# Kernel optimization log

Measured on AMD Instinct MI355X. Metric: run time of the kernel, lower is better.

The kernel has to match this reference:

```python
"""One inference step of a 1-layer hybrid streaming encoder (Hymba-style parallel head groups).

Each layer: h = RMSNorm_pre(x); one combined input projection whose columns are partitioned into
  group A: forgetting attention (FoX), 8 heads x 64, q/k/v + per-head forget-gate logit + SiLU gate path (512)
  group B: differential attention, 4 heads, q/k halves 2x64, values 128, + SiLU gate path (512)
branch outputs (each multiplied by SiLU of its gate path) are concatenated (1024) -> one output projection
-> RMSNorm_post -> added to residual. FoX heads are per-frame causal with the cumulative log-forget bias;
diff heads are chunk-causal (CHUNK=64 block-causal mask) with a T5 relative-position bias table shared by all layers.

Inputs:
  x_prompt (BATCH, SEQ, D_MODEL), x_sample (DEC_BATCH, DEC_SEQ, D_MODEL)
  cache_fox_k, cache_fox_v  (DEPTH, DEC_BATCH, PAST_LEN, FOX_HEADS, FOX_HD)
  cache_fox_logf            (DEPTH, DEC_BATCH, PAST_LEN, FOX_HEADS)
  cache_diff_k              (DEPTH, DEC_BATCH, PAST_LEN, DIFF_HEADS, 2*DIFF_HD)   [k1 | k2]
  cache_diff_v              (DEPTH, DEC_BATCH, PAST_LEN, DIFF_HEADS, 2*DIFF_HD)
  weights (per layer, leading DEPTH axis) and rel_bias (NUM_BUCKETS, DIFF_HEADS) shared across layers.
Output tuple:
  (y_prompt (BATCH,SEQ,D), y_sample (DEC_BATCH,DEC_SEQ,D),
   fox_k_prompt, fox_v_prompt (DEPTH,BATCH,SEQ,FOX_HEADS,FOX_HD), fox_logf_prompt (DEPTH,BATCH,SEQ,FOX_HEADS),
   diff_k_prompt, diff_v_prompt (DEPTH,BATCH,SEQ,DIFF_HEADS,2*DIFF_HD),
   fox_k_sample, fox_v_sample (DEPTH,DEC_BATCH,DEC_SEQ,FOX_HEADS,FOX_HD), fox_logf_sample (DEPTH,DEC_BATCH,DEC_SEQ,FOX_HEADS),
   diff_k_sample, diff_v_sample (DEPTH,DEC_BATCH,DEC_SEQ,DIFF_HEADS,2*DIFF_HD))
"""
import math
import jax, jax.numpy as jnp
from jax import lax
import numpy as np

D_MODEL = 1024
BATCH = 1
SEQ = 16384
DEPTH = 1
DEC_BATCH = 32
DEC_SEQ = 64
PAST_LEN = 4096

CHUNK = 64
QBLOCK = 128
MIX_WIDTH = D_MODEL
FOX_HEADS = 8
FOX_HD = MIX_WIDTH // 2 // FOX_HEADS
FOX_W = FOX_HEADS * FOX_HD
DIFF_HEADS = 4
DIFF_HD = MIX_WIDTH // 2 // (2 * DIFF_HEADS)
DIFF_W = DIFF_HEADS * 2 * DIFF_HD
NUM_BUCKETS = 32
MAX_DISTANCE = 128
EPS = 1e-6
NEG_INF = -1e30
IN_SPLITS = (FOX_W, FOX_W, FOX_W, FOX_HEADS, FOX_W, DIFF_W, DIFF_W, DIFF_W, DIFF_W)
IN_COLS = sum(IN_SPLITS)
SPLIT_POINTS = [int(c) for c in np.cumsum(IN_SPLITS)[:-1]]


def rmsnorm(x, g):
    xf = x.astype(jnp.float32)
    y = xf * lax.rsqrt(jnp.mean(xf * xf, axis=-1, keepdims=True) + EPS)
    return (y * g.astype(jnp.float32)).astype(x.dtype)


def t5_bucket(rel):
    """T5 bidirectional bucket of rel = key_pos - query_pos (int32)."""
    half = NUM_BUCKETS // 2
    max_exact = half // 2
    ret = jnp.where(rel > 0, half, 0)
    n = jnp.abs(rel)
    nf = jnp.maximum(n, 1).astype(jnp.float32)
    large = max_exact + (jnp.log(nf / max_exact) / math.log(MAX_DISTANCE / max_exact)
                         * (half - max_exact)).astype(jnp.int32)
    large = jnp.minimum(large, half - 1)
    return ret + jnp.where(n < max_exact, n, large)


def _to_blocks(a, qb):
    b, sq = a.shape[:2]
    a = a.reshape((b, sq // qb, qb) + a.shape[2:])
    return jnp.moveaxis(a, 1, 0)


def _from_blocks(a):
    a = jnp.moveaxis(a, 0, 1)
    return a.reshape((a.shape[0], a.shape[1] * a.shape[2]) + a.shape[3:])


def fox_attention(q, k, v, cum_q, cum_k, q_pos, k_pos):
    """Forgetting attention. q (B,Sq,H,dh); k,v (B,Sk,H,dh); cum_* = cumulative log-forget (B,S,H) f32.
    logit[t,s] = q_t.k_s/sqrt(dh) + cum[t] - cum[s], mask s <= t (per-frame causal)."""
    qb = min(QBLOCK, q.shape[1])
    scale = FOX_HD ** -0.5
    cum_kT = jnp.swapaxes(cum_k, 1, 2)

    def block(args):
        qi, ci, pi = args
        s = jnp.einsum('bqhd,bkhd->bhqk', qi, k).astype(jnp.float32) * scale
        s = s + jnp.swapaxes(ci, 1, 2)[..., :, None] - cum_kT[..., None, :]
        s = jnp.where(k_pos[None, :] <= pi[:, None], s, NEG_INF)
        p = jax.nn.softmax(s, axis=-1).astype(v.dtype)
        return jnp.einsum('bhqk,bkhd->bqhd', p, v)

    out = lax.map(block, (_to_blocks(q, qb), _to_blocks(cum_q, qb), q_pos.reshape(-1, qb)))
    return _from_blocks(out)


def diff_attention(q1, q2, k1, k2, v, lam, rel_bias, q_pos, k_pos):
    """Differential attention: (softmax(q1k1+b) - lam*softmax(q2k2+b)) v, chunk-causal mask.
    q* (B,Sq,H,dh); k* (B,Sk,H,dh); v (B,Sk,H,2dh); rel_bias (NUM_BUCKETS,H)."""
    qb = min(QBLOCK, q1.shape[1])
    scale = DIFF_HD ** -0.5
    k_chunk = k_pos // CHUNK

    def block(args):
        q1i, q2i, pi = args
        bias = jnp.moveaxis(rel_bias[t5_bucket(k_pos[None, :] - pi[:, None])], -1, 0).astype(jnp.float32)
        mask = k_chunk[None, :] <= (pi // CHUNK)[:, None]

        def probs(qi, ki):
            s = jnp.einsum('bqhd,bkhd->bhqk', qi, ki).astype(jnp.float32) * scale + bias
            return jax.nn.softmax(jnp.where(mask, s, NEG_INF), axis=-1)

        p = probs(q1i, k1) - lam * probs(q2i, k2)
        return jnp.einsum('bhqk,bkhd->bqhd', p.astype(v.dtype), v)

    out = lax.map(block, (_to_blocks(q1, qb), _to_blocks(q2, qb), q_pos.reshape(-1, qb)))
    return _from_blocks(out)


def mixer_layer(x, past, g_pre, w_in, b_f, lq1, lk1, lq2, lk2, subln_g, w_out, g_post, rel_bias, layer_idx):
    """x (B,S,D); past = None or (fox_k, fox_v, fox_logf, diff_k, diff_v) cached rows of P earlier frames."""
    b, s, _ = x.shape
    h = rmsnorm(x, g_pre)
    proj = jnp.einsum('bsd,dc->bsc', h, w_in)
    fq, fk, fv, ff, fg, dq, dk, dv, dg = jnp.split(proj, SPLIT_POINTS, axis=-1)
    fq = fq.reshape(b, s, FOX_HEADS, FOX_HD)
    fk = fk.reshape(b, s, FOX_HEADS, FOX_HD)
    fv = fv.reshape(b, s, FOX_HEADS, FOX_HD)
    logf = jax.nn.log_sigmoid(ff.astype(jnp.float32) + b_f.astype(jnp.float32))
    dq = dq.reshape(b, s, DIFF_HEADS, 2 * DIFF_HD)
    dk = dk.reshape(b, s, DIFF_HEADS, 2 * DIFF_HD)
    dv = dv.reshape(b, s, DIFF_HEADS, 2 * DIFF_HD)
    new_rows = (fk, fv, logf.astype(x.dtype), dk, dv)

    if past is None:
        p_len = 0
        fk_all, fv_all, logf_all, dk_all, dv_all = fk, fv, logf, dk, dv
    else:
        pk, pv, plogf, pdk, pdv = past
        p_len = pk.shape[1]
        fk_all = jnp.concatenate([pk.astype(fk.dtype), fk], axis=1)
        fv_all = jnp.concatenate([pv.astype(fv.dtype), fv], axis=1)
        logf_all = jnp.concatenate([plogf.astype(jnp.float32), logf], axis=1)
        dk_all = jnp.concatenate([pdk.astype(dk.dtype), dk], axis=1)
        dv_all = jnp.concatenate([pdv.astype(dv.dtype), dv], axis=1)
    k_pos = jnp.arange(p_len + s, dtype=jnp.int32)
    q_pos = k_pos[p_len:]

    cum = jnp.cumsum(logf_all, axis=1)
    fox_o = fox_attention(fq, fk_all, fv_all, cum[:, p_len:], cum, q_pos, k_pos).reshape(b, s, FOX_W)

    lam_init = 0.8 - 0.6 * math.exp(-0.3 * layer_idx)
    lam = (jnp.exp(jnp.sum(lq1.astype(jnp.float32) * lk1.astype(jnp.float32)))
           - jnp.exp(jnp.sum(lq2.astype(jnp.float32) * lk2.astype(jnp.float32))) + lam_init)
    diff_o = diff_attention(dq[..., :DIFF_HD], dq[..., DIFF_HD:], dk_all[..., :DIFF_HD], dk_all[..., DIFF_HD:],
                            dv_all, lam, rel_bias, q_pos, k_pos)
    diff_o = (rmsnorm(diff_o, subln_g) * (1.0 - lam_init)).reshape(b, s, DIFF_W)

    mixed = jnp.concatenate([fox_o * jax.nn.silu(fg), diff_o * jax.nn.silu(dg)], axis=-1)
    out = jnp.einsum('bsc,cd->bsd', mixed, w_out)
    return x + rmsnorm(out, g_post), new_rows


def setup_inputs(seed: int = 0) -> dict:
    key = jax.random.key(seed)
    ks = jax.random.split(key, 20)
    f32 = jnp.float32
    cache_shape_f = (DEPTH, DEC_BATCH, PAST_LEN, FOX_HEADS, FOX_HD)
    cache_shape_d = (DEPTH, DEC_BATCH, PAST_LEN, DIFF_HEADS, 2 * DIFF_HD)
    return {
        "x_prompt": jax.random.normal(ks[0], (BATCH, SEQ, D_MODEL), f32),
        "x_sample": jax.random.normal(ks[1], (DEC_BATCH, DEC_SEQ, D_MODEL), f32),
        "cache_fox_k": jax.random.normal(ks[2], cache_shape_f, f32),
        "cache_fox_v": jax.random.normal(ks[3], cache_shape_f, f32),
        "cache_fox_logf": jax.nn.log_sigmoid(3.0 + jax.random.normal(ks[4], (DEPTH, DEC_BATCH, PAST_LEN, FOX_HEADS), f32)),
        "cache_diff_k": jax.random.normal(ks[5], cache_shape_d, f32),
        "cache_diff_v": jax.random.normal(ks[6], cache_shape_d, f32),
        "norm_pre_g": 1.0 + 0.02 * jax.random.normal(ks[7], (DEPTH, D_MODEL), f32),
        "w_in": jax.random.normal(ks[8], (DEPTH, D_MODEL, IN_COLS), f32) * D_MODEL ** -0.5,
        "forget_bias": 3.0 + 0.1 * jax.random.normal(ks[9], (DEPTH, FOX_HEADS), f32),
        "lambda_q1": 0.1 * jax.random.normal(ks[10], (DEPTH, DIFF_HD), f32),
        "lambda_k1": 0.1 * jax.random.normal(ks[11], (DEPTH, DIFF_HD), f32),
        "lambda_q2": 0.1 * jax.random.normal(ks[12], (DEPTH, DIFF_HD), f32),
        "lambda_k2": 0.1 * jax.random.normal(ks[13], (DEPTH, DIFF_HD), f32),
        "subln_g": 1.0 + 0.02 * jax.random.normal(ks[14], (DEPTH, 2 * DIFF_HD), f32),
        "w_out": jax.random.normal(ks[15], (DEPTH, MIX_WIDTH, D_MODEL), f32) * MIX_WIDTH ** -0.5,
        "norm_post_g": 1.0 + 0.02 * jax.random.normal(ks[16], (DEPTH, D_MODEL), f32),
        "rel_bias": 0.5 * jax.random.normal(ks[17], (NUM_BUCKETS, DIFF_HEADS), f32),
    }


def reference(x_prompt, x_sample, cache_fox_k, cache_fox_v, cache_fox_logf, cache_diff_k, cache_diff_v,
              norm_pre_g, w_in, forget_bias, lambda_q1, lambda_k1, lambda_q2, lambda_k2, subln_g, w_out,
              norm_post_g, rel_bias):
    y_p = x_prompt
    y_s = x_sample
    rows_p = []
    rows_s = []
    for l in range(DEPTH):
        params = (norm_pre_g[l], w_in[l], forget_bias[l], lambda_q1[l], lambda_k1[l], lambda_q2[l],
                  lambda_k2[l], subln_g[l], w_out[l], norm_post_g[l], rel_bias)
        y_p, new_p = mixer_layer(y_p, None, *params, l)
        past = (cache_fox_k[l], cache_fox_v[l], cache_fox_logf[l], cache_diff_k[l], cache_diff_v[l])
        y_s, new_s = mixer_layer(y_s, past, *params, l)
        rows_p.append(new_p)
        rows_s.append(new_s)
    fox_k_p = jnp.stack([r[0] for r in rows_p], axis=0)
    fox_v_p = jnp.stack([r[1] for r in rows_p], axis=0)
    fox_logf_p = jnp.stack([r[2] for r in rows_p], axis=0)
    diff_k_p = jnp.stack([r[3] for r in rows_p], axis=0)
    diff_v_p = jnp.stack([r[4] for r in rows_p], axis=0)
    fox_k_s = jnp.stack([r[0] for r in rows_s], axis=0)
    fox_v_s = jnp.stack([r[1] for r in rows_s], axis=0)
    fox_logf_s = jnp.stack([r[2] for r in rows_s], axis=0)
    diff_k_s = jnp.stack([r[3] for r in rows_s], axis=0)
    diff_v_s = jnp.stack([r[4] for r in rows_s], axis=0)
    return (y_p, y_s, fox_k_p, fox_v_p, fox_logf_p, diff_k_p, diff_v_p,
            fox_k_s, fox_v_s, fox_logf_s, diff_k_s, diff_v_s)
```

## Files before the change

### kernel.hip

```cpp
#include <hip/hip_runtime.h>
#include <cstdio>
#include <cstdint>
#define GAS __attribute__((address_space(1)))
#define LAS __attribute__((address_space(3)))
namespace pg8 {
#define PG8_LAS __attribute__((address_space(3)))
typedef unsigned short bf16_t;
typedef short bf16x8 __attribute__((ext_vector_type(8)));
typedef float f32x4 __attribute__((ext_vector_type(4)));
typedef unsigned u32x4 __attribute__((ext_vector_type(4)));
constexpr int BM = 256, BK = 64, HALF = 128, HTB = HALF * BK * 2  , STAGE_BYTES = 8 * HTB, NXCD = 8, WGM = 8;

__host__ __device__ __forceinline__ int lds_byte(int r, int c) { const int st = (r >> 4) * 2 + (c >> 5), rr = r & 15, cc = c & 31, ob = rr * 64 + cc * 2; return st * 1024 + (ob ^ (((ob >> 9) & 1) << 5)); }
__host__ __device__ __forceinline__ void stage_rc(int b, int& R, int& C) { const int st = b / 1024, sb = b % 1024, swz = sb ^ (((sb >> 9) & 1) << 5); R = (st >> 1) * 16 + swz / 64; C = (st & 1) * 32 + (swz % 64) / 2; }
__host__ __device__ __forceinline__ int perm32(int rho) { const int n = rho >> 4, i = rho & 15; return 8 * (i >> 2) + 4 * n + (i & 3); }

struct Unit { int pm, pn; };
struct Gemm { const bf16_t* A; const bf16_t* Bt; int M, N, K; };

struct StaticOrder {
    int nM, nN, nwg, G, c;
    __host__ __device__ void init(int M, int N, int G_, int c_) { nM = M / BM; nN = N / BM; nwg = nM * nN; G = G_; c = c_; }
    __host__ __device__ bool next(int i, Unit& u) const {
        const long L = (long)i * G + c; if (L >= nwg) return false;
// ... 220 lines not shown
#define XB_TOP      3328
#define XB_TOPGEN   3392
#define XCD_BAR_WORDS 3456
#define XB_SPIN_CAP (1u << 18)

__device__ __forceinline__ unsigned xb_ld(unsigned* p)              { return __hip_atomic_load(p, __ATOMIC_RELAXED, __HIP_MEMORY_SCOPE_AGENT); }
__device__ __forceinline__ unsigned xb_add(unsigned* p, unsigned v) { return __hip_atomic_fetch_add(p, v, __ATOMIC_RELAXED, __HIP_MEMORY_SCOPE_AGENT); }
__device__ __forceinline__ unsigned xb_xcc_id() { return (unsigned)__builtin_amdgcn_s_getreg((3 << 11) | 20) & 0xFu; }
#define XB_SPIN(cond, bar) do { unsigned _sp = 0; while (cond) { __builtin_amdgcn_s_sleep(1); \
    if ((++_sp & 255u) == 0u) { if (xb_ld(&(bar)[XB_TMO])) break; if (_sp > XB_SPIN_CAP) { atomicAdd(&(bar)[XB_TMO], 1u); break; } } } } while (0)

struct XcdBarrier {
    unsigned* bar; unsigned x;
    volatile LAS unsigned* st;
};

__device__ __forceinline__ XcdBarrier xcd_barrier_post(unsigned* bar, volatile LAS unsigned* st) {
    XcdBarrier b; b.bar = bar; b.x = xb_xcc_id(); b.st = st;
    if (threadIdx.x == 0) (void)xb_add(&bar[XB_XCNT(b.x)], 1u);
    return b;
}
__device__ __forceinline__ void xcd_barrier_complete(unsigned* bar, unsigned x, unsigned& nloc, unsigned& nx) {
    const unsigned G = gridDim.x * gridDim.y * gridDim.z;
    unsigned sum, cnt, mine, sp = 0u;
    for (;;) {
        sum = 0u; cnt = 0u; mine = 0u;
#pragma unroll
        for (unsigned j = 0; j < 16; ++j) { const unsigned c = xb_ld(&bar[XB_XCNT(j)]); sum += c; cnt += (c > 0u) ? 1u : 0u; mine = (j == x) ? c : mine; }
        if (sum == G) break;
        __builtin_amdgcn_s_sleep(1);
        if ((++sp & 255u) == 0u) { if (xb_ld(&bar[XB_TMO])) break; if (sp > XB_SPIN_CAP) { atomicAdd(&bar[XB_TMO], 1u); break; } }
    }
    nloc = mine > 0u ? mine : 1u; nx = cnt > 0u ? cnt : 1u;
}

__device__ __forceinline__ void xcd_barrier(const XcdBarrier& b) {
    asm volatile("s_waitcnt vmcnt(0)" ::: "memory");
    __syncthreads();
    if (threadIdx.x == 0) {
        unsigned* bar = b.bar;
        __builtin_amdgcn_s_waitcnt(0);
        unsigned nloc = b.st[0], nx = b.st[1];
        if (nloc == 0u) { xcd_barrier_complete(bar, b.x, nloc, nx); b.st[0] = nloc; b.st[1] = nx; }
        const unsigned old = xb_add(&bar[XB_XSUB(b.x)], 1u);
        const unsigned gen = old / nloc;
        if (old + 1u == (gen + 1u) * nloc) {
            __builtin_amdgcn_fence(__ATOMIC_RELEASE, "agent");
            asm volatile("s_waitcnt vmcnt(0)" ::: "memory");
            const unsigned og = xb_add(&bar[XB_TOP], 1u);
            const unsigned tg = og / nx;
            if (og + 1u == (tg + 1u) * nx) xb_add(&bar[XB_TOPGEN], 1u);
            else XB_SPIN(xb_ld(&bar[XB_TOPGEN]) == tg, bar);
            __builtin_amdgcn_fence(__ATOMIC_ACQUIRE, "agent");
            xb_add(&bar[XB_XGEN(b.x)], 1u);
            asm volatile("s_waitcnt vmcnt(0)" ::: "memory");
        } else {
            XB_SPIN(xb_ld(&bar[XB_XGEN(b.x)]) == gen, bar);
            __builtin_amdgcn_fence(__ATOMIC_ACQUIRE, "agent");
            asm volatile("s_waitcnt vmcnt(0)" ::: "memory");
        }
    }
    __syncthreads();
}

constexpr int NWAVES = 8;
#ifndef LBW
#define LBW 2
#endif
constexpr int D = 1024, NP = 16384, NS = 2048, MT = NP + NS;
constexpr int PAST = 4096, NB = 32;
constexpr int WIN_LD = 4104;
constexpr float EPSN = 1e-6f;
constexpr float LOG2E = 1.4426950408889634f;
constexpr float C2 = 0.125f * LOG2E;
constexpr float NEGBIG = -1e30f;
constexpr float SKIP_THR = 48.0f;
constexpr float RESC_THR = 8.0f;
constexpr size_t O_FKP = 18874368, O_FVP = 27262976, O_LFP = 35651584, O_DKP = 35782656, O_DVP = 44171264, O_FKS = 52559872, O_FVS = 53608448, O_LFS = 54657024, O_DKS = 54673408, O_DVS = 55721984, O_TOTAL = 56770560;
constexpr size_t MiB = 1u << 20;
constexpr size_t WS_CTL = 0, CTL_ZERO_BYTES = 65536;
constexpr size_t WS_WTIN = 2 * MiB, WS_WTOUT = 10 * MiB, WS_LCUM = 12 * MiB, WS_TTOT = 13 * MiB, WS_LC = 14 * MiB, WS_TC = 18 * MiB, WS_SS = 19 * MiB;
constexpr size_t WS_H = 32 * MiB;
constexpr size_t WS_SEG = 68 * MiB, SEG_BYTES = 18 * MiB;
constexpr size_t WS_STASH = 212 * MiB;
constexpr size_t WS_OUTF = 244 * MiB;
constexpr size_t WS_END = 316 * MiB;
constexpr int CW_BAR = 4096;
constexpr int CW_Q0 = 64, CW_Q1 = 128, CW_Q2 = 192, CW_Q3 = 256;
constexpr int CW_NRM = 512;
constexpr int RING_BYTES = 131072;
constexpr int MISC_OFF = RING_BYTES;
constexpr int LDS_BYTES = 147456;

typedef unsigned short bf16;
typedef unsigned v4u __attribute__((ext_vector_type(4)));
typedef float f32x4 __attribute__((ext_vector_type(4)));
typedef float f32x16 __attribute__((ext_vector_type(16)));
typedef short bf16x8 __attribute__((ext_vector_type(8)));
typedef short s16x4 __attribute__((ext_vector_type(4)));
typedef short v4i16_t __attribute__((ext_vector_type(4)));
#define LDS_WAIT() asm volatile("s_waitcnt lgkmcnt(0)" ::: "memory")

__device__ __forceinline__ unsigned f2bf(float f) { unsigned u = __builtin_bit_cast(unsigned, f); return (u + 0x7fffu + ((u >> 16) & 1u)) >> 16; }
typedef float f32x2_t __attribute__((ext_vector_type(2))); typedef __bf16 bf16x2_t __attribute__((ext_vector_type(2)));
__device__ __forceinline__ unsigned pk2(float lo, float hi) { f32x2_t v = {lo, hi}; bf16x2_t b = __builtin_convertvector(v, bf16x2_t); return __builtin_bit_cast(unsigned, b); }
__device__ __forceinline__ float bf2f(unsigned short b) { return __builtin_bit_cast(float, (unsigned)b << 16); }
__device__ __forceinline__ float wave_sum(float v) {
#pragma unroll
    for (int o = 1; o < 64; o <<= 1) v += __shfl_xor(v, o);
    return v;
}
__device__ __forceinline__ unsigned ldu(const unsigned* p) { return __hip_atomic_load(p, __ATOMIC_RELAXED, __HIP_MEMORY_SCOPE_AGENT); }
__device__ __forceinline__ int crow(int r, int hi) { return (r & 3) + 8 * (r >> 2) + 4 * hi; }

struct Args {
    const float* x_p; const float* x_s; const float* ck; const float* cv; const float* clf; const float* cdk; const float* cdv;
    const float* g_pre; const float* w_in; const float* b_f; const float* lq1; const float* lk1; const float* lq2; const float* lk2;
    const float* subln; const float* w_out; const float* g_post; const float* relb;
    float* out; unsigned char* ws;
};

__device__ __forceinline__ void p0_transpose_item(const float* W, int ldw, int K, int nblk, int split, int skip, bf16* WT, LAS float* scr, int item, int lane) {
    const int kb = item / nblk, nb = item % nblk, k0 = 64 * kb, n0 = 32 * nb, w0 = n0 + (n0 >= split ? skip : 0);
#pragma unroll 8
    for (int i = 0; i < 32; ++i) { const int kk = 2 * i + (lane >> 5); scr[kk * 33 + (lane & 31)] = W[(size_t)(k0 + kk) * ldw + w0 + (lane & 31)]; }
    LDS_WAIT(); asm volatile("" ::: "memory");
    const int c = lane & 7;
#pragma unroll
    for (int j = 0; j < 4; ++j) { const int n = (lane >> 3) + 8 * j; const LAS float* s = scr + (8 * c) * 33 + n;
        v4u o; o.x = pk2(s[0 * 33], s[1 * 33]); o.y = pk2(s[2 * 33], s[3 * 33]); o.z = pk2(s[4 * 33], s[5 * 33]); o.w = pk2(s[6 * 33], s[7 * 33]);
        *(v4u*)(WT + (size_t)(n0 + n) * K + k0 + 8 * c) = o; }
    LDS_WAIT(); asm volatile("" ::: "memory");
}

__device__ __forceinline__ void p0_prologue(const Args& A, LAS unsigned char* lds, int vcu, int G) {
    const int tid = threadIdx.x, lane = tid & 63, wave = __builtin_amdgcn_readfirstlane(tid >> 6);
    const int gw = vcu * NWAVES + wave, NGW = G * NWAVES;
    {
        LAS float* scr = (LAS float*)(lds + wave * 16384);
        bf16* WTin = (bf16*)(A.ws + WS_WTIN); bf16* WTout = (bf16*)(A.ws + WS_WTOUT);
        constexpr int I_IN = (D / 64) * (4096 / 32), I_OUT = (D / 64) * (D / 32);
        for (int it = gw; it < I_IN + I_OUT; it += NGW) {
            if (it < I_IN) p0_transpose_item(A.w_in, WIN_LD, D, 4096 / 32, 1536, 8, WTin, scr, it, lane);
            else p0_transpose_item(A.w_out, D, D, D / 32, 1 << 30, 0, WTout, scr, it - I_IN, lane);
        }
    }
    {
        float* LC = (float*)(A.ws + WS_LC); float* TC = (float*)(A.ws + WS_TC);
        for (int ch = gw; ch < NB * 64; ch += NGW) {
            const float* src = A.clf + (size_t)ch * 512 + lane * 8;
            f32x4 a = *(const f32x4*)src, b = *(const f32x4*)(src + 4);
            float v[8] = {a[0], a[1], a[2], a[3], b[0], b[1], b[2], b[3]};
#pragma unroll
            for (int o = 1; o < 64; o <<= 1) {
#pragma unroll
                for (int j = 0; j < 8; ++j) { const float t = __shfl_up(v[j], o); if (lane >= o) v[j] += t; }
            }
            float* dst = LC + (size_t)ch * 512 + lane * 8;
            *(f32x4*)dst = (f32x4){v[0], v[1], v[2], v[3]}; *(f32x4*)(dst + 4) = (f32x4){v[4], v[5], v[6], v[7]};
            if (lane == 63) { float* t = TC + (size_t)ch * 8; *(f32x4*)t = (f32x4){v[0], v[1], v[2], v[3]}; *(f32x4*)(t + 4) = (f32x4){v[4], v[5], v[6], v[7]}; }
        }
    }
    __syncthreads();
    {
        LAS float* wff = (LAS float*)lds;
        LAS float* lfb = (LAS float*)(lds + 32768);
        for (int i = tid; i < 1024 * 8; i += 512) wff[i] = A.w_in[(size_t)(i >> 3) * WIN_LD + 1536 + (i & 7)];
        __syncthreads();
        bf16* H = (bf16*)(A.ws + WS_H); float* LCUM = (float*)(A.ws + WS_LCUM); float* TTOT = (float*)(A.ws + WS_TTOT);
        f32x4 g[4];
#pragma unroll
        for (int j = 0; j < 4; ++j) g[j] = *(const f32x4*)(A.g_pre + 4 * lane + 256 * j);
        const float bfv = A.b_f[lane & 7];
        for (int blk = vcu; blk < MT / 64; blk += G) {
            for (int i = 0; i < 8; ++i) {
                const int rl = wave * 8 + i, row = blk * 64 + rl;
                const float* xr = (row < NP) ? (A.x_p + (size_t)row * D) : (A.x_s + (size_t)(row - NP) * D);
                f32x4 v[4]; float s = 0.f;
#pragma unroll
                for (int j = 0; j < 4; ++j) { v[j] = *(const f32x4*)(xr + 4 * lane + 256 * j); s += (v[j][0] * v[j][0] + v[j][1] * v[j][1]) + (v[j][2] * v[j][2] + v[j][3] * v[j][3]); }
                const float rstd = 1.0f / sqrtf(wave_sum(s) * (1.0f / D) + EPSN);
                float ff[8] = {0.f, 0.f, 0.f, 0.f, 0.f, 0.f, 0.f, 0.f};
                unsigned long long* o8 = (unsigned long long*)(H + (size_t)row * D) + lane;
#pragma unroll
                for (int j = 0; j < 4; ++j) {
                    const f32x4 hv = v[j] * rstd * g[j];
                    o8[64 * j] = (unsigned long long)pk2(hv[0], hv[1]) | ((unsigned long long)pk2(hv[2], hv[3]) << 32);
#pragma unroll
                    for (int e = 0; e < 4; ++e) { const LAS float* wr = wff + (size_t)(256 * j + 4 * lane + e) * 8; const f32x4 w0 = *(const LAS f32x4*)wr, w1 = *(const LAS f32x4*)(wr + 4);
                        ff[0] += hv[e] * w0[0]; ff[1] += hv[e] * w0[1]; ff[2] += hv[e] * w0[2]; ff[3] += hv[e] * w0[3];
                        ff[4] += hv[e] * w1[0]; ff[5] += hv[e] * w1[1]; ff[6] += hv[e] * w1[2]; ff[7] += hv[e] * w1[3]; }
                }
                float z = 0.f;
#pragma unroll
                for (int j = 0; j < 8; ++j) { const float t = wave_sum(ff[j]); z = ((lane & 7) == j) ? t : z; }
                z += bfv;
                const float lf = fminf(z, 0.f) - log1pf(expf(-fabsf(z)));
                if (lane < 8) { lfb[rl * 8 + lane] = lf;
                    if (row < NP) A.out[O_LFP + (size_t)row * 8 + lane] = lf; else A.out[O_LFS + (size_t)(row - NP) * 8 + lane] = lf; }
            }
            __syncthreads();
            if (tid < 8) { float run = 0.f;
                for (int r = 0; r < 64; ++r) { run += lfb[r * 8 + tid]; LCUM[(size_t)(blk * 64 + r) * 8 + tid] = run; }
                TTOT[blk * 8 + tid] = run; }
            __syncthreads();
        }
    }
}

constexpr int AL_K = 0, AL_V = 16384, AL_STG = 0, AL_CK = 65536, AL_WSF = 66048, AL_TOT = 68096, AL_DD = 69184, AL_TAB = 70272, AL_MISC = 73344;

__device__ __forceinline__ s16x4 vtr(const LAS unsigned char* p) { return __builtin_bit_cast(s16x4, __builtin_amdgcn_ds_read_tr16_b64_v4i16((LAS v4i16_t*)p)); }
__device__ __forceinline__ bf16x8 cvt8(const f32x4 a, const f32x4 b) {
    v4u w; w.x = pk2(a[0], a[1]); w.y = pk2(a[2], a[3]); w.z = pk2(b[0], b[1]); w.w = pk2(b[2], b[3]); return __builtin_bit_cast(bf16x8, w); }

struct AttnCtx {
    const bf16 *QF, *KF, *VF, *GF, *DQ, *DK, *DV, *GD; bf16* MIX;
    const float *LCUM, *TTOT, *LC, *TC;
    const float *ck, *cv, *cdk, *cdv;
    const float* subln; float lam; float* stash; const unsigned* nrm;
};

template <int KIND>
__device__ __forceinline__ void attn_unit(const AttnCtx& C, int u, LAS unsigned char* lds) {
    constexpr bool FOX = (KIND == 0 || KIND == 2), SAMPLE = (KIND >= 2);
    constexpr int DV = FOX ? 64 : 128, NDB = DV / 32, NMAP = FOX ? 1 : 2, NVC = DV / 64;
    int tid = threadIdx.x; asm volatile("" : "+v"(tid));
    const int lane = tid & 63, r32 = lane & 31, hi = lane >> 5; const int wid = __builtin_amdgcn_readfirstlane(tid >> 6);
    int h, qb = 0, b = 0, NT, qrow, qpos, tref;
    if (KIND == 0) { h = u & 7; qb = 63 - (u >> 3); }
    else if (KIND == 1) { h = u & 3; qb = 63 - (u >> 2); }
    else if (KIND == 2) { h = u & 7; b = u >> 3; }
    else { h = u & 3; b = u >> 2; }
    if (!SAMPLE) { NT = 4 * qb + 4; qrow = 256 * qb + 32 * wid + r32; qpos = qrow; tref = 4 * qb; }
    else { NT = 65; qrow = NP + b * 64 + 32 * (wid & 1) + r32; qpos = PAST + 32 * (wid & 1) + r32; tref = 64; }
    const bool compute_wave = SAMPLE ? (wid < 2) : true;
    LAS float* ckt = (LAS float*)(lds + AL_CK); LAS float* wsf = (LAS float*)(lds + AL_WSF) + wid * 64;
    LAS float* tot = (LAS float*)(lds + AL_TOT); LAS float* dd = (LAS float*)(lds + AL_DD); const LAS float* tab = (const LAS float*)(lds + AL_TAB) + h * 192;
    float cq = 0.f;
    if (FOX) {
        __syncthreads();
        for (int c = tid; c < NT; c += 512) { float t;
            if (!SAMPLE) t = C.TTOT[c * 8 + h]; else t = (c < 64) ? C.TC[(size_t)(b * 64 + c) * 8 + h] : C.TTOT[(256 + b) * 8 + h];
            tot[c] = t; }
        __syncthreads();
        if (wid == 0) {
            float loc[4]; float run = 0.f;
#pragma unroll
            for (int j = 0; j < 4; ++j) { const int c = tref - 1 - (4 * lane + j); const float v = (c >= 0) ? tot[c] : 0.f; run += v; loc[j] = run; }
            float incl = run;
#pragma unroll
            for (int o = 1; o < 64; o <<= 1) { const float t = __shfl_up(incl, o); if (lane >= o) incl += t; }
            const float excl = incl - run;
#pragma unroll
            for (int j = 0; j < 4; ++j) { const int c = tref - 1 - (4 * lane + j); if (c >= 0) dd[c] = -(excl + loc[j]); }
            if (lane == 0) { float s = 0.f; dd[tref] = 0.f; for (int c = tref + 1; c < NT; ++c) { s += tot[c - 1]; dd[c] = s; } }
            if (KIND == 0) {
                const float qn2 = __uint_as_float(ldu(C.nrm + h * 2)) + __uint_as_float(ldu(C.nrm + h * 2 + 1)), kn2 = __uint_as_float(ldu(C.nrm + 16 + h * 2)) + __uint_as_float(ldu(C.nrm + 16 + h * 2 + 1));
                const float thr_nat = (SKIP_THR + 2.0f * 1.01f * sqrtf(qn2 * kn2)) * (1.0f / LOG2E);
                const float lq0 = __uint_as_float(ldu((const unsigned*)(C.LCUM + (size_t)(256 * qb) * 8 + h)));
                LDS_WAIT();
                int cnt = 0;
#pragma unroll
                for (int j = 0; j < 4; ++j) { const int c = tref - 1 - (4 * lane + j); if (c >= 0 && (lq0 - dd[c + 1]) <= -thr_nat) ++cnt; }
#pragma unroll
                for (int o = 1; o < 64; o <<= 1) cnt += __shfl_xor(cnt, o);
                if (lane == 0) ((LAS int*)(lds + AL_MISC))[8] = cnt;
            }
        }
        __syncthreads();
        const int qc = SAMPLE ? 64 : (qrow >> 6);
        cq = (dd[qc] + C.LCUM[(size_t)qrow * 8 + h]) * LOG2E;
    }
    int t_start = 0;
    if (KIND == 0) t_start = ((const LAS int*)(lds + AL_MISC))[8];
    const int kkey = (tid & 7) + 8 * (tid >> 6), kc = (tid >> 3) & 7; const int kdst = kc * 1024 + kkey * 16;
    for (int map = 0; map < NMAP; ++map) {
        bf16x8 qr[4];
        { const bf16* qsrc = FOX ? (C.QF + (size_t)qrow * 512 + h * 64) : (C.DQ + (size_t)qrow * 512 + h * 128 + map * 64);
#pragma unroll
          for (int d0 = 0; d0 < 4; ++d0) qr[d0] = *(const bf16x8*)(qsrc + d0 * 16 + hi * 8); }
        f32x16 o[NDB];
#pragma unroll
        for (int d = 0; d < NDB; ++d) o[d] = (f32x16){0.f,0.f,0.f,0.f,0.f,0.f,0.f,0.f,0.f,0.f,0.f,0.f,0.f,0.f,0.f,0.f};
        float m_run = NEGBIG, l_run = 0.f;
        v4u kraw[2]; v4u vraw[NVC][2]; float ckraw = 0.f;
        kraw[0] = (v4u){0,0,0,0}; kraw[1] = (v4u){0,0,0,0};
#pragma unroll
        for (int i = 0; i < NVC; ++i) { vraw[i][0] = (v4u){0,0,0,0}; vraw[i][1] = (v4u){0,0,0,0}; }
        auto stage_load = [&](int t) {
            const bool f32src = SAMPLE && (t < 64);
            if (f32src) {
                const float* kp;
                if (FOX) kp = C.ck + ((size_t)(b * PAST + t * 64 + kkey) * 8 + h) * 64 + kc * 8;
                else kp = C.cdk + ((size_t)(b * PAST + t * 64 + kkey) * 4 + h) * 128 + map * 64 + kc * 8;
                kraw[0] = *(const v4u*)kp; kraw[1] = *(const v4u*)(kp + 4);
#pragma unroll
                for (int i = 0; i < NVC; ++i) { const int idx = tid + 512 * i, vkey = idx / (DV / 8), vc = idx % (DV / 8);
                    const float* vp = FOX ? (C.cv + ((size_t)(b * PAST + t * 64 + vkey) * 8 + h) * 64 + vc * 8) : (C.cdv + ((size_t)(b * PAST + t * 64 + vkey) * 4 + h) * 128 + vc * 8);
                    vraw[i][0] = *(const v4u*)vp; vraw[i][1] = *(const v4u*)(vp + 4); }
            } else {
                const size_t krow = SAMPLE ? (size_t)(NP + b * 64 + kkey) : (size_t)(t * 64 + kkey);
                const bf16* kp = FOX ? (C.KF + krow * 512 + h * 64 + kc * 8) : (C.DK + krow * 512 + h * 128 + map * 64 + kc * 8);
                kraw[0] = *(const v4u*)kp;
#pragma unroll
                for (int i = 0; i < NVC; ++i) { const int idx = tid + 512 * i, vkey = idx / (DV / 8), vc = idx % (DV / 8);
                    const size_t vrow = SAMPLE ? (size_t)(NP + b * 64 + vkey) : (size_t)(t * 64 + vkey);
                    const bf16* vp = FOX ? (C.VF + vrow * 512 + h * 64 + vc * 8) : (C.DV + vrow * 512 + h * 128 + vc * 8);
                    vraw[i][0] = *(const v4u*)vp; }
            }
            if (FOX && tid < 64) {
                float lv;
                if (SAMPLE) lv = (t < 64) ? C.LC[(size_t)(b * PAST + t * 64 + tid) * 8 + h] : C.LCUM[(size_t)(NP + b * 64 + tid) * 8 + h];
                else lv = C.LCUM[(size_t)(t * 64 + tid) * 8 + h];
                ckraw = lv;
            }
        };
        auto stage_write = [&](int t, int buf) {
            const bool f32src = SAMPLE && (t < 64);
            LAS unsigned char* kb = lds + AL_K + buf * 8192; LAS unsigned char* vb = lds + AL_V + buf * 16384;
            if (f32src) *(LAS bf16x8*)(kb + kdst) = cvt8(__builtin_bit_cast(f32x4, kraw[0]), __builtin_bit_cast(f32x4, kraw[1])); else *(LAS v4u*)(kb + kdst) = kraw[0];
#pragma unroll
            for (int i = 0; i < NVC; ++i) { const int idx = tid + 512 * i, vkey = idx / (DV / 8), vc = idx % (DV / 8);
                const int vdst = (vc >> 2) * 4096 + (vkey >> 4) * 1024 + (vkey & 15) * 64 + (vc & 3) * 16;
                if (f32src) *(LAS bf16x8*)(vb + vdst) = cvt8(__builtin_bit_cast(f32x4, vraw[i][0]), __builtin_bit_cast(f32x4, vraw[i][1])); else *(LAS v4u*)(vb + vdst) = vraw[i][0]; }
            if (FOX && tid < 64) ckt[buf * 64 + tid] = (dd[t] + ckraw) * LOG2E;
        };
        __syncthreads();
        stage_load(t_start); stage_write(t_start, t_start & 1);
        __syncthreads();
        for (int t = t_start; t < NT; ++t) {
            const int buf = t & 1;
            if (t + 1 < NT) stage_load(t + 1);
            if (compute_wave) {
                const LAS unsigned char* kt = lds + AL_K + buf * 8192; const LAS unsigned char* vt = lds + AL_V + buf * 16384;
                f32x16 p0, p1;
                if (FOX) {
#pragma unroll
                    for (int gq = 0; gq < 4; ++gq) { const f32x4 a = *(const LAS f32x4*)(ckt + buf * 64 + 8 * gq + 4 * hi), bq = *(const LAS f32x4*)(ckt + buf * 64 + 32 + 8 * gq + 4 * hi);
#pragma unroll
                        for (int e = 0; e < 4; ++e) { p0[4 * gq + e] = cq - a[e]; p1[4 * gq + e] = cq - bq[e]; } }
                } else {
                    const bool far_t = SAMPLE ? (t <= 61) : (t <= 4 * qb - 3);
                    const float c15 = far_t ? tab[0] : 0.f;
#pragma unroll
                    for (int r = 0; r < 16; ++r) { p0[r] = c15; p1[r] = c15; }
                }
                const LAS unsigned char* kbp = kt + hi * 1024 + r32 * 16;
#pragma unroll
                for (int d0 = 0; d0 < 4; ++d0) {
                    const bf16x8 b0 = *(const LAS bf16x8*)(kbp + d0 * 2048), b1 = *(const LAS bf16x8*)(kbp + d0 * 2048 + 512);
                    p0 = __builtin_amdgcn_mfma_f32_32x32x16_bf16(b0, qr[d0], p0, 0, 0, 0);
                    p1 = __builtin_amdgcn_mfma_f32_32x32x16_bf16(b1, qr[d0], p1, 0, 0, 0);
                }
                if (!FOX) {
                    const bool far_t = SAMPLE ? (t <= 61) : (t <= 4 * qb - 3);
#ifndef T_NONEAR
                    if (!far_t) {
#pragma unroll
                        for (int r = 0; r < 16; ++r) { const int rel0 = t * 64 + crow(r, hi) - qpos; int i0 = rel0 < -128 ? -128 : rel0; i0 = i0 > 63 ? 63 : i0; int i1 = rel0 + 32 < -128 ? -128 : rel0 + 32; i1 = i1 > 63 ? 63 : i1;
                            p0[r] += tab[i0 + 128]; p1[r] += tab[i1 + 128]; }
                    }
#endif
                    if (!SAMPLE) { if (t > (qpos >> 6)) {
#pragma unroll
                        for (int r = 0; r < 16; ++r) { p0[r] = NEGBIG; p1[r] = NEGBIG; } } }
                } else {
                    const bool band = SAMPLE ? (t == 64) : (t >= 4 * qb);
                    if (band) { const int kb0 = (SAMPLE ? PAST : t * 64);
#pragma unroll
                        for (int r = 0; r < 16; ++r) { const int kv = kb0 + crow(r, hi); if (kv > qpos) p0[r] = NEGBIG; if (kv + 32 > qpos) p1[r] = NEGBIG; } }
                }
                float rm = fmaxf(p0[0], p1[0]);
#pragma unroll
                for (int r = 1; r < 16; ++r) rm = fmaxf(rm, fmaxf(p0[r], p1[r]));
                rm = fmaxf(rm, __shfl_xor(rm, 32));
                if (__any(rm > m_run + RESC_THR)) {
                    const float m_new = fmaxf(m_run, rm); const float alpha = __builtin_amdgcn_exp2f(m_run - m_new); m_run = m_new;
                    l_run *= alpha;
                    if (hi == 0) wsf[r32] = alpha;
#pragma unroll
                    for (int gq = 0; gq < 4; ++gq) { const f32x4 a = *(const LAS f32x4*)(wsf + 8 * gq + 4 * hi);
#pragma unroll
                        for (int d = 0; d < NDB; ++d)
#pragma unroll
                            for (int e = 0; e < 4; ++e) o[d][4 * gq + e] *= a[e]; }
                }
                float rs = 0.f;
#pragma unroll
                for (int r = 0; r < 16; ++r) { p0[r] = __builtin_amdgcn_exp2f(p0[r] - m_run); p1[r] = __builtin_amdgcn_exp2f(p1[r] - m_run); rs += p0[r] + p1[r]; }
                l_run += rs;
                v4u pw[4];
                pw[0] = (v4u){pk2(p0[0], p0[1]), pk2(p0[2], p0[3]), pk2(p0[4], p0[5]), pk2(p0[6], p0[7])};
                pw[1] = (v4u){pk2(p0[8], p0[9]), pk2(p0[10], p0[11]), pk2(p0[12], p0[13]), pk2(p0[14], p0[15])};
                pw[2] = (v4u){pk2(p1[0], p1[1]), pk2(p1[2], p1[3]), pk2(p1[4], p1[5]), pk2(p1[6], p1[7])};
                pw[3] = (v4u){pk2(p1[8], p1[9]), pk2(p1[10], p1[11]), pk2(p1[12], p1[13]), pk2(p1[14], p1[15])};
                const LAS unsigned char* vp = vt + ((lane >> 4) & 1) * 32 + (lane & 3) * 8 + (4 * hi + ((lane & 15) >> 2)) * 64;
#pragma unroll
                for (int d = 0; d < NDB; ++d)
#pragma unroll
                    for (int ks = 0; ks < 4; ++ks) {
                        const s16x4 lo = vtr(vp + d * 4096 + ks * 1024), hh = vtr(vp + d * 4096 + ks * 1024 + 512);
                        const bf16x8 vf = (bf16x8){lo[0], lo[1], lo[2], lo[3], hh[0], hh[1], hh[2], hh[3]};
                        o[d] = __builtin_amdgcn_mfma_f32_32x32x16_bf16(__builtin_bit_cast(bf16x8, pw[ks]), vf, o[d], 0, 0, 0);
                        if (ks == 3) __builtin_amdgcn_sched_barrier(0);
                    }
            }
            if (t + 1 < NT) stage_write(t + 1, buf ^ 1);
            __syncthreads();
        }
        if (compute_wave) {
            int tidf = threadIdx.x; asm volatile("" : "+v"(tidf));
            const int lanef = tidf & 63;
            float lt = l_run + __shfl_xor(l_run, 32);
            const float inv = 1.0f / lt;
            if (hi == 0) wsf[r32] = inv;
            float rinv[16];
#pragma unroll
            for (int gq = 0; gq < 4; ++gq) { const f32x4 a = *(const LAS f32x4*)(wsf + 8 * gq + 4 * hi); rinv[4 * gq] = a[0]; rinv[4 * gq + 1] = a[1]; rinv[4 * gq + 2] = a[2]; rinv[4 * gq + 3] = a[3]; }
            const int rowb = SAMPLE ? (NP + b * 64 + 32 * (wid & 1)) : (256 * qb + 32 * wid);
            if (!FOX && map == 0) {
                f32x4* st = (f32x4*)(C.stash + ((size_t)blockIdx.x * 512 + tidf) * (NDB * 16));
#pragma unroll
                for (int d = 0; d < NDB; ++d)
#pragma unroll
                    for (int gq = 0; gq < 4; ++gq) st[d * 4 + gq] = (f32x4){o[d][4 * gq] * rinv[4 * gq], o[d][4 * gq + 1] * rinv[4 * gq + 1], o[d][4 * gq + 2] * rinv[4 * gq + 2], o[d][4 * gq + 3] * rinv[4 * gq + 3]};
            } else {
                LAS bf16* stg = (LAS bf16*)(lds + AL_STG) + wid * (32 * DV);
                if (FOX) {
#pragma unroll
                    for (int d = 0; d < NDB; ++d)
#pragma unroll
                        for (int r = 0; r < 16; ++r) stg[crow(r, hi) * DV + 32 * d + r32] = (bf16)f2bf(o[d][r] * rinv[r]);
                } else {
                    const f32x4* st = (const f32x4*)(C.stash + ((size_t)blockIdx.x * 512 + tidf) * (NDB * 16));
#pragma unroll
                    for (int d = 0; d < NDB; ++d)
#pragma unroll
                        for (int gq = 0; gq < 4; ++gq) { const f32x4 s1 = st[d * 4 + gq];
#pragma unroll
                            for (int e = 0; e < 4; ++e) { const int r = 4 * gq + e; stg[crow(r, hi) * DV + 32 * d + r32] = (bf16)f2bf(s1[e] - C.lam * (o[d][r] * rinv[r])); } }
                }
                LDS_WAIT(); asm volatile("" ::: "memory");
                constexpr int LPR = DV / 8;
                constexpr int RPP = 64 / LPR;
                const int cl = lanef % LPR;
#pragma unroll
                for (int ps = 0; ps < 32 / RPP; ++ps) {
                    const int rl = ps * RPP + lanef / LPR; const size_t row = (size_t)(rowb + rl);
                    const v4u sv = *(const LAS v4u*)(stg + rl * DV + cl * 8);
                    float xv[8];
                    xv[0] = __builtin_bit_cast(float, sv.x << 16); xv[1] = __builtin_bit_cast(float, sv.x & 0xffff0000u); xv[2] = __builtin_bit_cast(float, sv.y << 16); xv[3] = __builtin_bit_cast(float, sv.y & 0xffff0000u);
                    xv[4] = __builtin_bit_cast(float, sv.z << 16); xv[5] = __builtin_bit_cast(float, sv.z & 0xffff0000u); xv[6] = __builtin_bit_cast(float, sv.w << 16); xv[7] = __builtin_bit_cast(float, sv.w & 0xffff0000u);
                    const bf16* gp = FOX ? (C.GF + row * 512 + h * 64 + cl * 8) : (C.GD + row * 512 + h * 128 + cl * 8);
                    const v4u gv = *(const v4u*)gp;
                    float gg[8];
                    gg[0] = __builtin_bit_cast(float, gv.x << 16); gg[1] = __builtin_bit_cast(float, gv.x & 0xffff0000u); gg[2] = __builtin_bit_cast(float, gv.y << 16); gg[3] = __builtin_bit_cast(float, gv.y & 0xffff0000u);
                    gg[4] = __builtin_bit_cast(float, gv.z << 16); gg[5] = __builtin_bit_cast(float, gv.z & 0xffff0000u); gg[6] = __builtin_bit_cast(float, gv.w << 16); gg[7] = __builtin_bit_cast(float, gv.w & 0xffff0000u);
                    if (!FOX) {
                        float sq = 0.f;
#pragma unroll
                        for (int e = 0; e < 8; ++e) sq += xv[e] * xv[e];
#pragma unroll
                        for (int s = 1; s < LPR; s <<= 1) sq += __shfl_xor(sq, s);
                        const float rs = (1.0f / sqrtf(sq * (1.0f / 128.0f) + EPSN)) * 0.8f;
                        const f32x4 s0 = *(const f32x4*)(C.subln + cl * 8), s1 = *(const f32x4*)(C.subln + cl * 8 + 4);
#pragma unroll
                        for (int e = 0; e < 4; ++e) { xv[e] *= rs * s0[e]; xv[4 + e] *= rs * s1[e]; }
                    }
                    v4u ov; ov.x = pk2(xv[0] * gg[0], xv[1] * gg[1]); ov.y = pk2(xv[2] * gg[2], xv[3] * gg[3]); ov.z = pk2(xv[4] * gg[4], xv[5] * gg[5]); ov.w = pk2(xv[6] * gg[6], xv[7] * gg[7]);
                    bf16* op = FOX ? (C.MIX + row * 1024 + h * 64 + cl * 8) : (C.MIX + row * 1024 + 512 + h * 128 + cl * 8);
                    *(v4u*)op = ov;
                }
            }
        }
    }
}

template <int KIND>
__device__ __forceinline__ void attn_queue(const AttnCtx& C, unsigned* head, int nunits, LAS unsigned char* lds) {
    volatile LAS unsigned* slot = (volatile LAS unsigned*)(lds + AL_MISC);
    for (;;) {
        __syncthreads();
        if (threadIdx.x == 0) slot[0] = __hip_atomic_fetch_add(head, 1u, __ATOMIC_RELAXED, __HIP_MEMORY_SCOPE_AGENT);
        __syncthreads();
        const unsigned u = slot[0];
        if (u >= (unsigned)nunits) break;
        attn_unit<KIND>(C, (int)u, lds);
    }
}

__device__ __forceinline__ int t5_bucket(int rel) {
    const int n = rel < 0 ? -rel : rel; int bk;
    if (n < 8) bk = n; else bk = n < 12 ? 8 : n < 16 ? 9 : n < 23 ? 10 : n < 32 ? 11 : n < 46 ? 12 : n < 64 ? 13 : n < 91 ? 14 : 15;
    return bk + (rel > 0 ? 16 : 0);
}

__global__ void __launch_bounds__(NWAVES * 64, LBW) fwd_kernel(Args A) {
    extern __shared__ __attribute__((aligned(16))) unsigned char lds_raw[];
    LAS unsigned char* lds = (LAS unsigned char*)lds_raw;
    const int tid = threadIdx.x, lane = tid & 63; const int wave = __builtin_amdgcn_readfirstlane(tid >> 6);
    const int G = gridDim.x; const int bx = blockIdx.x; const int vcu = (G % 8 == 0) ? (bx % 8) * (G / 8) + bx / 8 : bx;
    volatile LAS unsigned* MISC = (volatile LAS unsigned*)(lds + MISC_OFF);
    for (int i = tid; i < (LDS_BYTES - MISC_OFF) / 4; i += NWAVES * 64) MISC[i] = 0u;
    __syncthreads();
    unsigned* ctl = (unsigned*)(A.ws + WS_CTL);
    XcdBarrier bar = xcd_barrier_post(ctl + CW_BAR, MISC + 8);

    p0_prologue(A, lds, vcu, G);
    xcd_barrier(bar);

    {
        pg8::Gemm g{(const pg8::bf16_t*)(A.ws + WS_H), (const pg8::bf16_t*)(A.ws + WS_WTIN), MT, 4096, D};
        pg8::StaticOrder S; S.init(MT, 4096, G, bx);
        pg8::EpiIn E{(pg8::bf16_t*)(A.ws + WS_SEG), SEG_BYTES / 2, A.out, C2, ctl + CW_NRM};
        pg8::gemm_phase<pg8::EpiIn, pg8::StaticOrder, true, true>(lds, g, S, E);
    }
    xcd_barrier(bar);

    {
        AttnCtx C;
        C.QF = (const bf16*)(A.ws + WS_SEG); C.KF = C.QF + SEG_BYTES / 2; C.VF = C.KF + SEG_BYTES / 2; C.GF = C.VF + SEG_BYTES / 2;
        C.DQ = C.GF + SEG_BYTES / 2; C.DK = C.DQ + SEG_BYTES / 2; C.DV = C.DK + SEG_BYTES / 2; C.GD = C.DV + SEG_BYTES / 2;
        C.MIX = (bf16*)(A.ws + WS_H);
        C.LCUM = (const float*)(A.ws + WS_LCUM); C.TTOT = (const float*)(A.ws + WS_TTOT); C.LC = (const float*)(A.ws + WS_LC); C.TC = (const float*)(A.ws + WS_TC);
        C.ck = A.ck; C.cv = A.cv; C.cdk = A.cdk; C.cdv = A.cdv; C.subln = A.subln; C.stash = (float*)(A.ws + WS_STASH); C.nrm = ctl + CW_NRM;
        LAS float* tabw = (LAS float*)(lds + AL_TAB); LAS float* misc = (LAS float*)(lds + AL_MISC);
        if (wave == 0) {
            const float a = wave_sum(A.lq1[lane] * A.lk1[lane]), c = wave_sum(A.lq2[lane] * A.lk2[lane]);
            if (lane == 0) misc[4] = expf(a) - expf(c) + 0.2f;
        }
        for (int i = tid; i < 4 * 192; i += 512) { const int hh = i / 192, rel = (i % 192) - 128; tabw[i] = A.relb[t5_bucket(rel) * 4 + hh] * LOG2E; }
        __syncthreads();
        C.lam = misc[4];
#ifndef NO_K1
        attn_queue<1>(C, ctl + CW_Q0, 256, lds);
#endif
#ifndef NO_K3
        attn_queue<3>(C, ctl + CW_Q1, 128, lds);
#endif
#ifndef NO_K2
        attn_queue<2>(C, ctl + CW_Q2, 256, lds);
#endif
#ifndef NO_K0
        attn_queue<0>(C, ctl + CW_Q3, 512, lds);
#endif
    }
    xcd_barrier(bar);

    {
        pg8::Gemm g{(const pg8::bf16_t*)(A.ws + WS_H), (const pg8::bf16_t*)(A.ws + WS_WTOUT), MT, D, D};
        pg8::StaticOrder S; S.init(MT, D, G, bx);
        pg8::EpiOut E{(float*)(A.ws + WS_OUTF), (float*)(A.ws + WS_SS)};
        pg8::gemm_phase<pg8::EpiOut, pg8::StaticOrder, true, true>(lds, g, S, E);
    }
    xcd_barrier(bar);

    {
        const float* OUTF = (const float*)(A.ws + WS_OUTF); const float* SS = (const float*)(A.ws + WS_SS);
        const int gw = vcu * NWAVES + wave, NGW = G * NWAVES;
        f32x4 g[4];
#pragma unroll
        for (int j = 0; j < 4; ++j) g[j] = *(const f32x4*)(A.g_post + 4 * lane + 256 * j);
        for (int row = gw; row < MT; row += NGW) {
            const float sv = (lane < 16) ? SS[(size_t)row * 16 + lane] : 0.f;
            const float rstd = 1.0f / sqrtf(wave_sum(sv) * (1.0f / D) + EPSN);
            const float* xr = (row < NP) ? (A.x_p + (size_t)row * D) : (A.x_s + (size_t)(row - NP) * D);
            const float* orow = OUTF + (size_t)row * D; float* yr = A.out + (size_t)row * D;
#pragma unroll
            for (int j = 0; j < 4; ++j) { const f32x4 xv = *(const f32x4*)(xr + 4 * lane + 256 * j), ov = *(const f32x4*)(orow + 4 * lane + 256 * j);
                *(f32x4*)(yr + 4 * lane + 256 * j) = xv + ov * rstd * g[j]; }
        }
    }
}

extern "C" void kernel_launch(void* const* d_in, const int* in_sizes, int n_in, void* d_out, int out_size, void* d_ws, size_t ws_size, hipStream_t stream) {
    static int grid = 0;
    if (grid == 0) {
        if (n_in != 18 || in_sizes[0] != NP * D || (size_t)out_size != O_TOTAL || ws_size < WS_END) {
            fprintf(stderr, "kernel_launch: unexpected shapes: n_in %d in0 %d out %d ws %zu; nothing launched\n", n_in, n_in > 0 ? in_sizes[0] : -1, out_size, ws_size); grid = -1; return; }
        int dev = 0, cus = 0, per_cu = 0;
        if (hipGetDevice(&dev) != hipSuccess || hipDeviceGetAttribute(&cus, hipDeviceAttributeMultiprocessorCount, dev) != hipSuccess) { grid = -1; return; }
        if (hipFuncSetAttribute((const void*)fwd_kernel, hipFuncAttributeMaxDynamicSharedMemorySize, LDS_BYTES) != hipSuccess) { fprintf(stderr, "kernel_launch: hipFuncSetAttribute failed\n"); grid = -1; return; }
        if (hipOccupancyMaxActiveBlocksPerMultiprocessor(&per_cu, (const void*)fwd_kernel, NWAVES * 64, LDS_BYTES) != hipSuccess || per_cu < 1) {
            fprintf(stderr, "kernel_launch: occupancy query says %d blocks per CU; nothing launched\n", per_cu); (void)hipGetLastError(); grid = -1; return; }
        grid = cus;
    }
    if (grid < 0) return;
    (void)hipMemsetAsync((char*)d_ws + WS_CTL, 0, CTL_ZERO_BYTES, stream);
    Args a{};
    a.x_p = (const float*)d_in[0]; a.x_s = (const float*)d_in[1]; a.ck = (const float*)d_in[2]; a.cv = (const float*)d_in[3]; a.clf = (const float*)d_in[4];
    a.cdk = (const float*)d_in[5]; a.cdv = (const float*)d_in[6]; a.g_pre = (const float*)d_in[7]; a.w_in = (const float*)d_in[8]; a.b_f = (const float*)d_in[9];
    a.lq1 = (const float*)d_in[10]; a.lk1 = (const float*)d_in[11]; a.lq2 = (const float*)d_in[12]; a.lk2 = (const float*)d_in[13]; a.subln = (const float*)d_in[14];
    a.w_out = (const float*)d_in[15]; a.g_post = (const float*)d_in[16]; a.relb = (const float*)d_in[17];
    a.out = (float*)d_out; a.ws = (unsigned char*)d_ws;
    hipLaunchKernelGGL(fwd_kernel, dim3(grid), dim3(NWAVES * 64), LDS_BYTES, stream, a);
    const hipError_t le = hipPeekAtLastError();
    if (le != hipSuccess) fprintf(stderr, "kernel_launch: launch failed: %s\n", hipGetErrorName(le));
}
```

Measured before the change: 1.454 ms.

## Split prompt differential-attention units into two per-map work items with flag handoff

Each prompt diff-attention unit, which used to run both softmax maps in sequence, now becomes two queue items, one per map, so the queue grows from 256 to 512 entries. The map-0 item writes its normalized output to a stash slot indexed by unit and then publishes a release flag. The map-1 item spins on that flag before reading the stash and combining the two maps. This doubles parallelism for the longest units to improve load balance, at the cost of spin-wait stalls, extra global traffic through the stash, and a larger workspace. The spin has a bounded timeout that could silently produce wrong output if it expires, and the flags rely on control memory that is zeroed each launch.

```diff
diff --git a/kernel.hip b/kernel.hip
--- a/kernel.hip
+++ b/kernel.hip
@@ -326,11 +326,12 @@
 constexpr size_t WS_WTIN = 2 * MiB, WS_WTOUT = 10 * MiB, WS_LCUM = 12 * MiB, WS_TTOT = 13 * MiB, WS_LC = 14 * MiB, WS_TC = 18 * MiB, WS_SS = 19 * MiB;
 constexpr size_t WS_H = 32 * MiB;
 constexpr size_t WS_SEG = 68 * MiB, SEG_BYTES = 18 * MiB;
-constexpr size_t WS_STASH = 212 * MiB;
+constexpr size_t WS_STASH = 316 * MiB;
 constexpr size_t WS_OUTF = 244 * MiB;
-constexpr size_t WS_END = 316 * MiB;
+constexpr size_t WS_END = 380 * MiB;
 constexpr int CW_BAR = 4096;
 constexpr int CW_Q0 = 64, CW_Q1 = 128, CW_Q2 = 192, CW_Q3 = 256;
+constexpr int CW_FLAGS = 8192;
 constexpr int CW_NRM = 512;
 constexpr int RING_BYTES = 131072;
 constexpr int MISC_OFF = RING_BYTES;
@@ -462,7 +463,7 @@
     const bf16 *QF, *KF, *VF, *GF, *DQ, *DK, *DV, *GD; bf16* MIX;
     const float *LCUM, *TTOT, *LC, *TC;
     const float *ck, *cv, *cdk, *cdv;
-    const float* subln; float lam; float* stash; const unsigned* nrm;
+    const float* subln; float lam; float* stash; const unsigned* nrm; unsigned* flags;
 };
 
 template <int KIND>
@@ -471,9 +472,9 @@
     constexpr int DV = FOX ? 64 : 128, NDB = DV / 32, NMAP = FOX ? 1 : 2, NVC = DV / 64;
     int tid = threadIdx.x; asm volatile("" : "+v"(tid));
     const int lane = tid & 63, r32 = lane & 31, hi = lane >> 5; const int wid = __builtin_amdgcn_readfirstlane(tid >> 6);
-    int h, qb = 0, b = 0, NT, qrow, qpos, tref;
+    int h, qb = 0, b = 0, NT, qrow, qpos, tref, umap = 0;
     if (KIND == 0) { h = u & 7; qb = 63 - (u >> 3); }
-    else if (KIND == 1) { h = u & 3; qb = 63 - (u >> 2); }
+    else if (KIND == 1) { umap = u >> 8; h = u & 3; qb = 63 - ((u & 255) >> 2); }
     else if (KIND == 2) { h = u & 7; b = u >> 3; }
     else { h = u & 3; b = u >> 2; }
     if (!SAMPLE) { NT = 4 * qb + 4; qrow = 256 * qb + 32 * wid + r32; qpos = qrow; tref = 4 * qb; }
@@ -519,7 +520,8 @@
     int t_start = 0;
     if (KIND == 0) t_start = ((const LAS int*)(lds + AL_MISC))[8];
     const int kkey = (tid & 7) + 8 * (tid >> 6), kc = (tid >> 3) & 7; const int kdst = kc * 1024 + kkey * 16;
-    for (int map = 0; map < NMAP; ++map) {
+    const int map_lo = (KIND == 1) ? umap : 0, map_hi = (KIND == 1) ? umap + 1 : NMAP;
+    for (int map = map_lo; map < map_hi; ++map) {
         bf16x8 qr[4];
         { const bf16* qsrc = FOX ? (C.QF + (size_t)qrow * 512 + h * 64) : (C.DQ + (size_t)qrow * 512 + h * 128 + map * 64);
 #pragma unroll
@@ -664,11 +666,18 @@
             for (int gq = 0; gq < 4; ++gq) { const f32x4 a = *(const LAS f32x4*)(wsf + 8 * gq + 4 * hi); rinv[4 * gq] = a[0]; rinv[4 * gq + 1] = a[1]; rinv[4 * gq + 2] = a[2]; rinv[4 * gq + 3] = a[3]; }
             const int rowb = SAMPLE ? (NP + b * 64 + 32 * (wid & 1)) : (256 * qb + 32 * wid);
             if (!FOX && map == 0) {
-                f32x4* st = (f32x4*)(C.stash + ((size_t)blockIdx.x * 512 + tidf) * (NDB * 16));
+                const size_t slot = (KIND == 1) ? (size_t)(256 + (u & 255)) : (size_t)blockIdx.x;
+                f32x4* st = (f32x4*)(C.stash + (slot * 512 + tidf) * (NDB * 16));
 #pragma unroll
                 for (int d = 0; d < NDB; ++d)
 #pragma unroll
                     for (int gq = 0; gq < 4; ++gq) st[d * 4 + gq] = (f32x4){o[d][4 * gq] * rinv[4 * gq], o[d][4 * gq + 1] * rinv[4 * gq + 1], o[d][4 * gq + 2] * rinv[4 * gq + 2], o[d][4 * gq + 3] * rinv[4 * gq + 3]};
+                if (KIND == 1) {
+                    asm volatile("s_waitcnt vmcnt(0)" ::: "memory");
+                    __syncthreads();
+                    if (tidf == 0) { __builtin_amdgcn_fence(__ATOMIC_RELEASE, "agent"); asm volatile("s_waitcnt vmcnt(0)" ::: "memory");
+                        __hip_atomic_store(C.flags + 16 * (u & 255), 1u, __ATOMIC_RELAXED, __HIP_MEMORY_SCOPE_AGENT); }
+                }
             } else {
                 LAS bf16* stg = (LAS bf16*)(lds + AL_STG) + wid * (32 * DV);
                 if (FOX) {
@@ -677,7 +686,13 @@
 #pragma unroll
                         for (int r = 0; r < 16; ++r) stg[crow(r, hi) * DV + 32 * d + r32] = (bf16)f2bf(o[d][r] * rinv[r]);
                 } else {
-                    const f32x4* st = (const f32x4*)(C.stash + ((size_t)blockIdx.x * 512 + tidf) * (NDB * 16));
+                    const size_t slot = (KIND == 1) ? (size_t)(256 + (u & 255)) : (size_t)blockIdx.x;
+                    if (KIND == 1) {
+                        if (tidf == 0) { unsigned sp = 0; while (__hip_atomic_load(C.flags + 16 * (u & 255), __ATOMIC_RELAXED, __HIP_MEMORY_SCOPE_AGENT) == 0u) { __builtin_amdgcn_s_sleep(8); if (++sp > (1u << 22)) break; }
+                            __builtin_amdgcn_fence(__ATOMIC_ACQUIRE, "agent"); asm volatile("s_waitcnt vmcnt(0)" ::: "memory"); }
+                        __syncthreads();
+                    }
+                    const f32x4* st = (const f32x4*)(C.stash + (slot * 512 + tidf) * (NDB * 16));
 #pragma unroll
                     for (int d = 0; d < NDB; ++d)
 #pragma unroll
@@ -768,7 +783,7 @@
         C.DQ = C.GF + SEG_BYTES / 2; C.DK = C.DQ + SEG_BYTES / 2; C.DV = C.DK + SEG_BYTES / 2; C.GD = C.DV + SEG_BYTES / 2;
         C.MIX = (bf16*)(A.ws + WS_H);
         C.LCUM = (const float*)(A.ws + WS_LCUM); C.TTOT = (const float*)(A.ws + WS_TTOT); C.LC = (const float*)(A.ws + WS_LC); C.TC = (const float*)(A.ws + WS_TC);
-        C.ck = A.ck; C.cv = A.cv; C.cdk = A.cdk; C.cdv = A.cdv; C.subln = A.subln; C.stash = (float*)(A.ws + WS_STASH); C.nrm = ctl + CW_NRM;
+        C.ck = A.ck; C.cv = A.cv; C.cdk = A.cdk; C.cdv = A.cdv; C.subln = A.subln; C.stash = (float*)(A.ws + WS_STASH); C.nrm = ctl + CW_NRM; C.flags = ctl + CW_FLAGS;
         LAS float* tabw = (LAS float*)(lds + AL_TAB); LAS float* misc = (LAS float*)(lds + AL_MISC);
         if (wave == 0) {
             const float a = wave_sum(A.lq1[lane] * A.lk1[lane]), c = wave_sum(A.lq2[lane] * A.lk2[lane]);
@@ -778,7 +793,14 @@
         __syncthreads();
         C.lam = misc[4];
 #ifndef NO_K1
-        attn_queue<1>(C, ctl + CW_Q0, 256, lds);
+        attn_queue<1>(C, ctl + CW_Q0, 512, lds);
+#endif
+#ifdef PROBE_PD2
+        attn_queue<1>(C, ctl + 768, 512, lds);
+#endif
+#ifdef PROBE_S2
+        attn_queue<3>(C, ctl + 832, 128, lds);
+        attn_queue<2>(C, ctl + 896, 256, lds);
 #endif
 #ifndef NO_K3
         attn_queue<3>(C, ctl + CW_Q1, 128, lds);
```

Measured after the change: 1.321 ms. 9.1% less time.
